# Performance work log

Hardware: AMD Instinct MI355X
Metric: run time of the kernel (lower is better)

## Reference

```python
import math
import jax
import jax.numpy as jnp
from jax import lax


D_MODEL = 1024
BATCH = 32
SEQ = 2048
DEPTH = 2

N_A = DEPTH // 2
N_B = DEPTH - N_A
CONV_W = 3
D_FF = 2816
N_HEADS = 16
N_KV_GROUPS = 4
HPG = N_HEADS // N_KV_GROUPS
HEAD_DIM = 64
CMP_LEN = 32
CMP_STRIDE = 16
CMP_HIDDEN = 128
SLC_LEN = 64
N_SEL = 16
WINDOW = 512
Q_BLOCK = 128
BAND = WINDOW + Q_BLOCK
N_BUCKETS = 32
MAX_DISTANCE = 128
N_KV_SLOTS = 6
EPS = 1e-6
NEG = -1e30


def rmsnorm(x, g):
    xf = x.astype(jnp.float32)
    y = xf * lax.rsqrt(jnp.mean(xf * xf, axis=-1, keepdims=True) + EPS)
    return (y * g.astype(jnp.float32)).astype(x.dtype)


def causal_dwconv(u, w):
    s = u.shape[1]
    up = jnp.pad(u, ((0, 0), (CONV_W - 1, 0), (0, 0)))
    return sum(up[:, k:k + s] * w[k] for k in range(CONV_W))


def rel_bucket(dist):
    max_exact = N_BUCKETS // 2
    d = jnp.maximum(dist, 0)
    df = jnp.maximum(d, 1).astype(jnp.float32)
    large = max_exact + (jnp.log(df / max_exact) / math.log(MAX_DISTANCE / max_exact)
                         * (N_BUCKETS - max_exact)).astype(jnp.int32)
    return jnp.where(d < max_exact, d, jnp.minimum(large, N_BUCKETS - 1))


def short_conv_mixer(h, w_in, conv_w, w_out):
    bg, cg, v = jnp.split(h @ w_in, 3, axis=-1)
    return (bg * causal_dwconv(cg * v, conv_w)) @ w_out


def conv_ffn(h, w_up, conv_w, w_down):
    u = causal_dwconv(h @ w_up, conv_w)
    a, g = jnp.split(u, 2, axis=-1)
    return (jax.nn.silu(a) * g) @ w_down


def nsa_shared_kv(s, w_kv, cmp_pe, cmp_w1, cmp_b1, cmp_w2):
    b, n, _ = s.shape
    kv = (s @ w_kv).reshape(b, n, N_KV_SLOTS, N_KV_GROUPS, HEAD_DIM)
    n_c = (n - CMP_LEN) // CMP_STRIDE + 1
    n_s = n // SLC_LEN
    idx = (jnp.arange(n_c) * CMP_STRIDE)[:, None] + jnp.arange(CMP_LEN)[None, :]

    def compress(tok, j):
        blk = tok[:, idx] + cmp_pe[j][None, None, :, None, :]
        blk = blk.transpose(0, 1, 3, 2, 4).reshape(b, n_c, N_KV_GROUPS, CMP_LEN * HEAD_DIM)
        return jax.nn.gelu(blk @ cmp_w1[j] + cmp_b1[j]) @ cmp_w2[j]

    k_cmp = compress(kv[:, :, 0], 0)
    v_cmp = compress(kv[:, :, 1], 1)
    k_slc = kv[:, :, 2].reshape(b, n_s, SLC_LEN, N_KV_GROUPS, HEAD_DIM)
    v_slc = kv[:, :, 3].reshape(b, n_s, SLC_LEN, N_KV_GROUPS, HEAD_DIM)
    pad = ((0, 0), (WINDOW, 0), (0, 0), (0, 0))
    k_win = jnp.pad(kv[:, :, 4], pad)
    v_win = jnp.pad(kv[:, :, 5], pad)
    return (k_cmp, v_cmp, k_slc, v_slc, k_win, v_win)


def nsa_query_block(q, gate, qs, k_cmp, v_cmp, k_slc, v_slc, k_win, v_win, rel_bias, overlap):
    t_len = q.shape[0]
    n_c = k_cmp.shape[0]
    n_s = k_slc.shape[0]
    n_sel = min(N_SEL, n_s)
    garr = jnp.arange(N_KV_GROUPS)
    tb = rel_bias.astype(jnp.float32).reshape(N_BUCKETS, N_KV_GROUPS, HPG)
    qg = (q * HEAD_DIM ** -0.5).reshape(t_len, N_KV_GROUPS, HPG, HEAD_DIM).transpose(1, 2, 0, 3)
    t_pos = qs + jnp.arange(t_len)

    c_end = jnp.arange(n_c) * CMP_STRIDE + (CMP_LEN - 1)
    dist_c = t_pos[:, None] - c_end[None, :]
    mask_c = dist_c >= 0
    bias_c = tb[rel_bucket(dist_c)].transpose(2, 3, 0, 1)
    s_c = jnp.einsum('ghtd,cgd->ghtc', qg, k_cmp).astype(jnp.float32) + bias_c
    p_c = jax.nn.softmax(jnp.where(mask_c, s_c, NEG), axis=-1) * mask_c
    o_c = jnp.einsum('ghtc,cgd->ghtd', p_c.astype(v_cmp.dtype), v_cmp)

    imp = jnp.einsum('ghtc,cs->gts', p_c, overlap)
    cur = t_pos // SLC_LEN
    jb = jnp.arange(n_s)[None, :]
    forced = (jb == 0) | (jb == cur[:, None]) | (jb == cur[:, None] - 1)
    score = jnp.where(forced, jnp.inf, jnp.where(jb <= cur[:, None], imp, -jnp.inf))
    _, sel = lax.top_k(score, n_sel)
    key_pos = sel[..., None] * SLC_LEN + jnp.arange(SLC_LEN)
    dist_s = t_pos[None, :, None, None] - key_pos
    mask_s = dist_s >= 0
    ks = k_slc.transpose(2, 0, 1, 3)[garr[:, None, None], sel]
    vs = v_slc.transpose(2, 0, 1, 3)[garr[:, None, None], sel]
    bias_s = jnp.moveaxis(tb[rel_bucket(dist_s), garr[:, None, None, None]], -1, 1)
    s_s = jnp.einsum('ghtd,gtnld->ghtnl', qg, ks).astype(jnp.float32) + bias_s
    s_s = jnp.where(mask_s[:, None], s_s, NEG)
    p_s = jax.nn.softmax(s_s.reshape(N_KV_GROUPS, HPG, t_len, -1), axis=-1).reshape(s_s.shape)
    o_s = jnp.einsum('ghtnl,gtnld->ghtd', p_s.astype(vs.dtype), vs)

    kw = lax.dynamic_slice_in_dim(k_win, qs, BAND, axis=0)
    vw = lax.dynamic_slice_in_dim(v_win, qs, BAND, axis=0)
    key_pos_w = qs - WINDOW + jnp.arange(BAND)
    dist_w = t_pos[:, None] - key_pos_w[None, :]
    mask_w = (dist_w >= 0) & (dist_w < WINDOW) & (key_pos_w[None, :] >= 0)
    bias_w = tb[rel_bucket(dist_w)].transpose(2, 3, 0, 1)
    s_w = jnp.einsum('ghtd,kgd->ghtk', qg, kw).astype(jnp.float32) + bias_w
    p_w = jax.nn.softmax(jnp.where(mask_w, s_w, NEG), axis=-1)
    o_w = jnp.einsum('ghtk,kgd->ghtd', p_w.astype(vw.dtype), vw)

    g = gate.reshape(t_len, N_KV_GROUPS, HPG, 3).transpose(1, 2, 0, 3)
    o = g[..., 0:1] * o_c + g[..., 1:2] * o_s + g[..., 2:3] * o_w
    return o.transpose(2, 0, 1, 3).reshape(t_len, N_HEADS * HEAD_DIM)


def nsa_mixer(h, w_qg, w_o, kv, rel_bias):
    b, n, _ = h.shape
    k_cmp, v_cmp, k_slc, v_slc, k_win, v_win = kv
    n_c = k_cmp.shape[1]
    n_s = k_slc.shape[1]
    nq = n // Q_BLOCK
    c_start = jnp.arange(n_c)[:, None] * CMP_STRIDE
    s_start = jnp.arange(n_s)[None, :] * SLC_LEN
    overlap = ((c_start < s_start + SLC_LEN) & (c_start + CMP_LEN > s_start)).astype(jnp.float32)
    hd = N_HEADS * HEAD_DIM
    qg = h @ w_qg
    q = qg[..., :hd].reshape(b * nq, Q_BLOCK, N_HEADS, HEAD_DIM)
    gate = jax.nn.sigmoid(qg[..., hd:]).reshape(b * nq, Q_BLOCK, N_HEADS, 3)
    b_idx = jnp.repeat(jnp.arange(b), nq)
    q_start = jnp.tile(jnp.arange(nq) * Q_BLOCK, b)

    def step(args):
        qb, gb, bi, qs = args
        return nsa_query_block(qb, gb, qs, k_cmp[bi], v_cmp[bi], k_slc[bi], v_slc[bi],
                               k_win[bi], v_win[bi], rel_bias, overlap)

    o = lax.map(step, (q, gate, b_idx, q_start))
    return o.reshape(b, n, hd) @ w_o


def setup_inputs(seed: int = 0) -> dict:
    key = jax.random.key(seed)
    k = jax.random.split(key, 20)

    def nrm(kk, shape, scale):
        return jax.random.normal(kk, shape, jnp.float32) * scale

    def gain(kk, shape):
        return 1.0 + 0.02 * jax.random.normal(kk, shape, jnp.float32)

    d, f, hd = D_MODEL, D_FF, N_HEADS * HEAD_DIM
    return {
        'x': nrm(k[0], (BATCH, SEQ, d), 1.0),
        'mix_norm': gain(k[1], (DEPTH, d)),
        'a_w_in': nrm(k[2], (N_A, d, 3 * d), d ** -0.5),
        'a_conv': nrm(k[3], (N_A, CONV_W, d), CONV_W ** -0.5),
        'a_w_out': nrm(k[4], (N_A, d, d), d ** -0.5),
        'ffn_norm': gain(k[5], (DEPTH, d)),
        'ffn_up': nrm(k[6], (DEPTH, d, 2 * f), d ** -0.5),
        'ffn_conv': nrm(k[7], (DEPTH, CONV_W, 2 * f), CONV_W ** -0.5),
        'ffn_down': nrm(k[8], (DEPTH, f, d), f ** -0.5),
        'kv_norm': gain(k[9], (d,)),
        'w_kv': nrm(k[10], (d, N_KV_SLOTS * N_KV_GROUPS * HEAD_DIM), d ** -0.5),
        'cmp_pe': nrm(k[11], (2, CMP_LEN, HEAD_DIM), 0.1),
        'cmp_w1': nrm(k[12], (2, CMP_LEN * HEAD_DIM, CMP_HIDDEN), (CMP_LEN * HEAD_DIM) ** -0.5),
        'cmp_b1': nrm(k[13], (2, CMP_HIDDEN), 0.02),
        'cmp_w2': nrm(k[14], (2, CMP_HIDDEN, HEAD_DIM), CMP_HIDDEN ** -0.5),
        'b_w_qg': nrm(k[15], (N_B, d, hd + 3 * N_HEADS), d ** -0.5),
        'b_w_o': nrm(k[16], (N_B, hd, d), hd ** -0.5),
        'rel_bias': nrm(k[17], (N_BUCKETS, N_HEADS), 0.5),
        'final_norm': gain(k[18], (d,)),
    }


def reference(x, mix_norm, a_w_in, a_conv, a_w_out, ffn_norm, ffn_up, ffn_conv, ffn_down,
              kv_norm, w_kv, cmp_pe, cmp_w1, cmp_b1, cmp_w2, b_w_qg, b_w_o, rel_bias, final_norm):
    kv = None
    for layer in range(DEPTH):
        if layer < N_A:
            i = layer
            x = x + short_conv_mixer(rmsnorm(x, mix_norm[layer]), a_w_in[i], a_conv[i], a_w_out[i])
        else:
            i = layer - N_A
            if layer == N_A:
                kv = nsa_shared_kv(rmsnorm(x, kv_norm), w_kv, cmp_pe, cmp_w1, cmp_b1, cmp_w2)
            x = x + nsa_mixer(rmsnorm(x, mix_norm[layer]), b_w_qg[i], b_w_o[i], kv, rel_bias)
        x = x + conv_ffn(rmsnorm(x, ffn_norm[layer]), ffn_up[layer], ffn_conv[layer], ffn_down[layer])
    return rmsnorm(x, final_norm)
```

## Files before the change

kernel.hip:

```cpp
#include <hip/hip_runtime.h>
#include <hip/hip_cooperative_groups.h>
#include <cstdio>
namespace cg = cooperative_groups;

#define LAS __attribute__((address_space(3)))
typedef unsigned short bf16_t;
typedef short bf16x8 __attribute__((ext_vector_type(8)));
typedef float f32x4 __attribute__((ext_vector_type(4)));
typedef float f32x2 __attribute__((ext_vector_type(2)));
typedef unsigned u32x4 __attribute__((ext_vector_type(4)));
typedef unsigned u32x2 __attribute__((ext_vector_type(2)));

constexpr int NB = 32, SEQ = 2048, DM = 1024, DFF = 2816, MROWS = NB * SEQ;
constexpr int NKV = 1536, NQG = 1072, NKVQG = 2816, NCMP = 127;
constexpr int NTHREADS = 512;
constexpr int LDS_BYTES = 147456 + 16;

constexpr size_t WS_WIN = 0;
constexpr size_t WS_WOUT = WS_WIN + (size_t)3072 * 1024 * 2;
constexpr size_t WS_WUP0 = WS_WOUT + (size_t)1024 * 1024 * 2;
constexpr size_t WS_WUP1 = WS_WUP0 + (size_t)5632 * 1024 * 2;
constexpr size_t WS_WDN0 = WS_WUP1 + (size_t)5632 * 1024 * 2;
constexpr size_t WS_WDN1 = WS_WDN0 + (size_t)1024 * 2816 * 2;
constexpr size_t WS_WKVQG = WS_WDN1 + (size_t)1024 * 2816 * 2;
constexpr size_t WS_WO = WS_WKVQG + (size_t)2816 * 1024 * 2;
constexpr size_t WS_W1T = WS_WO + (size_t)1024 * 1024 * 2;
constexpr size_t WS_B1F = WS_W1T + (size_t)2 * 256 * 2048 * 2;
constexpr size_t WS_HB = 56ull << 20;
constexpr size_t WS_BIG = WS_HB + (size_t)MROWS * 1024 * 2;
constexpr size_t WS_KV = WS_BIG;
constexpr size_t WS_Q = WS_BIG + (size_t)MROWS * NKV * 2;
constexpr size_t WS_Y = WS_BIG + (size_t)MROWS * DFF * 2;
constexpr size_t WS_RAW = WS_Y + (size_t)MROWS * 1024 * 2;
constexpr size_t WS_GATE = WS_RAW + (size_t)16384 * 5632 * 2;
constexpr size_t WS_KCMP = WS_GATE + (size_t)MROWS * 48 * 4;
constexpr size_t WS_RS = WS_KCMP + (size_t)2 * 32 * 128 * 4 * 64 * 4;
constexpr size_t WS_KCB = WS_RS + (size_t)MROWS * 4;
constexpr size_t WS_HID = WS_KCB + (size_t)2 * 32 * 128 * 4 * 64 * 2;
constexpr size_t WS_SSP = WS_HID + (size_t)2 * 16384 * 128 * 4;
constexpr size_t WS_BAR = WS_SSP + (size_t)MROWS * 16 * 4;
constexpr size_t WS_END = WS_BAR + 16384;

__device__ __forceinline__ float bf2f(bf16_t b) { return __uint_as_float(((unsigned)b) << 16); }
__device__ __forceinline__ bf16_t f2bf(float f) { unsigned u = __float_as_uint(f); u += 0x7fffu + ((u >> 16) & 1u); return (bf16_t)(u >> 16); }
__device__ __forceinline__ unsigned cvt_pk_bf16(float lo, float hi) { unsigned r; asm volatile("v_cvt_pk_bf16_f32 %0, %1, %2" : "=v"(r) : "v"(lo), "v"(hi)); return r; }
__device__ __forceinline__ float wave_sum(float v) { for (int o = 32; o >= 1; o >>= 1) v += __shfl_xor(v, o); return v; }
__device__ __forceinline__ float wave_max(float v) { for (int o = 32; o >= 1; o >>= 1) v = fmaxf(v, __shfl_xor(v, o)); return v; }

__device__ __forceinline__ float gelu_tanh(float x) { const float u = 0.7978845608028654f * (x + 0.044715f * x * x * x); return 0.5f * x * (1.0f + tanhf(u)); }
// ... 47 lines not shown
    static constexpr bool PERM = true;
    const float* ssp; bf16_t* kv; bf16_t* q; float* gate;
    __device__ __forceinline__ void operator()(f32x4 (&acc)[2][2][4][2], const Unit& u, int ui, int wr, int wc, int fr, int fq) const {
        const int row0 = u.pm * BM + wr * 64 + fr, cin = wc * 32 + 8 * fq;
#pragma unroll
        for (int ai = 0; ai < 2; ++ai)
#pragma unroll
            for (int m = 0; m < 4; ++m) { const int row = row0 + ai * HALF + m * 16; const float s = row_scale16(ssp, row, fq);
#pragma unroll
                for (int bj = 0; bj < 2; ++bj) { f32x4 v0 = acc[ai][bj][m][0] * s, v1 = acc[ai][bj][m][1] * s; const int col = cin + bj * HALF;
                    if (u.pn < 6) { u32x4 w; w.x = cvt_pk_bf16(v0[0], v0[1]); w.y = cvt_pk_bf16(v0[2], v0[3]); w.z = cvt_pk_bf16(v1[0], v1[1]); w.w = cvt_pk_bf16(v1[2], v1[3]);
                        *(u32x4*)(kv + (size_t)row * NKV + u.pn * BM + col) = w; }
                    else if (u.pn < 10) { v0 *= 0.125f; v1 *= 0.125f; u32x4 w; w.x = cvt_pk_bf16(v0[0], v0[1]); w.y = cvt_pk_bf16(v0[2], v0[3]); w.z = cvt_pk_bf16(v1[0], v1[1]); w.w = cvt_pk_bf16(v1[2], v1[3]);
                        *(u32x4*)(q + (size_t)row * DM + (u.pn - 6) * BM + col) = w; }
                    else if (col < 48) { f32x4 g0, g1;
#pragma unroll
                        for (int j = 0; j < 4; ++j) { g0[j] = 1.0f / (1.0f + __expf(-v0[j])); g1[j] = 1.0f / (1.0f + __expf(-v1[j])); }
                        *(f32x4*)(gate + (size_t)row * 48 + col) = g0; *(f32x4*)(gate + (size_t)row * 48 + col + 4) = g1; } } }
    }
};

struct ChainOrder {
    int nP, nchain_x, G8, xcd, slot; bool live;
    __device__ void init(int nP_, int G, int c) { nP = nP_; G8 = G / 8; xcd = c % 8; slot = c / 8; nchain_x = (NB / 8) * nP; live = c < 8 * G8; }
    __device__ bool next(int i, Unit& u) const {
        const int ci = i >> 3, w = i & 7, Lx = ci * G8 + slot; if (!live || Lx >= nchain_x) return false;
        const int seq = (Lx & 3) * 8 + xcd; u.pn = Lx >> 2; u.pm = seq * 8 + w; return true; }
};
template <int CTRL> __device__ __forceinline__ float dppf(float old, float src) {
    return __builtin_bit_cast(float, __builtin_amdgcn_update_dpp(__builtin_bit_cast(int, old), __builtin_bit_cast(int, src), CTRL, 0xf, 0xf, false)); }

template <int MODE, bool SSP> struct EpiConvPair {
    static constexpr bool PERM = true;
    const float* rs; const float* cw; int cw_ld, goff; bf16_t* O; int ldo; LAS float* exch;
    __device__ __forceinline__ void operator()(f32x4 (&acc)[2][2][4][2], const Unit& u, int ui, int wr, int wc, int fr, int fq) const {
        const int row0 = u.pm * BM + wr * 64 + 4 * fr, lcol = wc * 32 + 8 * fq;
#pragma unroll
        for (int ai = 0; ai < 2; ++ai)
#pragma unroll
            for (int m = 0; m < 4; ++m) { const float sc = SSP ? row_scale16(rs, row0 + ai * HALF + m, fq) : rs[row0 + ai * HALF + m];
#pragma unroll
                for (int n = 0; n < 2; ++n) { if (MODE == 0) { acc[ai][0][m][n] *= sc; acc[ai][1][m][n] *= sc; } else acc[ai][0][m][n] = (acc[ai][0][m][n] * sc) * (acc[ai][1][m][n] * sc); } }
        LAS float* ex = exch + (ui & 1) * 2048;
        if (fr == 15) {
#pragma unroll
            for (int ai = 0; ai < 2; ++ai)
#pragma unroll
                for (int r = 0; r < 2; ++r) { LAS float* p = ex + ((ai * 2 + wr) * 2 + r) * 256 + lcol;
                    *(LAS f32x4*)p = acc[ai][0][2 + r][0]; *(LAS f32x4*)(p + 4) = acc[ai][0][2 + r][1];
                    if (MODE == 0) { *(LAS f32x4*)(p + 128) = acc[ai][1][2 + r][0]; *(LAS f32x4*)(p + 132) = acc[ai][1][2 + r][1]; } } }
        asm volatile("s_waitcnt lgkmcnt(0)" ::: "memory"); __builtin_amdgcn_s_barrier(); asm volatile("" ::: "memory"); __builtin_amdgcn_s_barrier(); asm volatile("" ::: "memory");
        const int f = u.pn * HALF + lcol;
        u32x2 keep[2][4];
#pragma unroll
        for (int n = 0; n < 2; ++n) {
            f32x4 wa[3], wg[3];
#pragma unroll
            for (int k = 0; k < 3; ++k) { wa[k] = *(const f32x4*)(cw + (size_t)k * cw_ld + f + 4 * n); if (MODE == 0) wg[k] = *(const f32x4*)(cw + (size_t)k * cw_ld + goff + f + 4 * n); }
#pragma unroll
            for (int ai = 0; ai < 2; ++ai) {
                const int blk = ai * 2 + wr;
                f32x4 ba2 = (f32x4){0.f, 0.f, 0.f, 0.f}, ba3 = ba2, bg2 = ba2, bg3 = ba2;
                const LAS float* src = nullptr;
                if (blk > 0) src = ex + (blk - 1) * 512; else if ((u.pm & 7) != 0) src = exch + ((ui & 1) ^ 1) * 2048 + 3 * 512;
                if (src != nullptr) { const LAS float* p = src + lcol + 4 * n; ba2 = *(const LAS f32x4*)p; ba3 = *(const LAS f32x4*)(p + 256);
                    if (MODE == 0) { bg2 = *(const LAS f32x4*)(p + 128); bg3 = *(const LAS f32x4*)(p + 256 + 128); } }
                float o[4][4];
#pragma unroll
                for (int j = 0; j < 4; ++j) {
                    const float v0 = acc[ai][0][0][n][j], v1 = acc[ai][0][1][n][j], v2 = acc[ai][0][2][n][j], v3 = acc[ai][0][3][n][j];
                    const float p2 = dppf<0x111>(ba2[j], v2), p3 = dppf<0x111>(ba3[j], v3);
                    const float w0 = wa[0][j], w1 = wa[1][j], w2 = wa[2][j];
                    float y[4] = {w2 * v0 + w1 * p3 + w0 * p2, w2 * v1 + w1 * v0 + w0 * p3, w2 * v2 + w1 * v1 + w0 * v0, w2 * v3 + w1 * v2 + w0 * v1};
                    if (MODE == 0) {
                        const float g0 = acc[ai][1][0][n][j], g1 = acc[ai][1][1][n][j], g2 = acc[ai][1][2][n][j], g3 = acc[ai][1][3][n][j];
                        const float q2 = dppf<0x111>(bg2[j], g2), q3 = dppf<0x111>(bg3[j], g3);
                        const float x0 = wg[0][j], x1 = wg[1][j], x2 = wg[2][j];
                        const float z[4] = {x2 * g0 + x1 * q3 + x0 * q2, x2 * g1 + x1 * g0 + x0 * q3, x2 * g2 + x1 * g1 + x0 * g0, x2 * g3 + x1 * g2 + x0 * g1};
#pragma unroll
                        for (int m = 0; m < 4; ++m) o[m][j] = y[m] * __builtin_amdgcn_rcpf(1.0f + __expf(-y[m])) * z[m];
                    } else {
#pragma unroll
                        for (int m = 0; m < 4; ++m) o[m][j] = y[m];
                    }
                }
#pragma unroll
                for (int m = 0; m < 4; ++m) { u32x2 w; w.x = cvt_pk_bf16(o[m][0], o[m][1]); w.y = cvt_pk_bf16(o[m][2], o[m][3]);
                    if (n == 0) keep[ai][m] = w;
                    else { u32x4 w4; w4.x = keep[ai][m].x; w4.y = keep[ai][m].y; w4.z = w.x; w4.w = w.y; __builtin_nontemporal_store(w4, (u32x4*)(O + (size_t)(row0 + ai * HALF + m) * ldo + f)); } }
            }
            __builtin_amdgcn_sched_barrier(0);
        }
    }
};
struct EpiCmpHidden {
    static constexpr bool PERM = true;
    const float* b1f; float* H;
    __device__ __forceinline__ void operator()(f32x4 (&acc)[2][2][4][2], const Unit& u, int ui, int wr, int wc, int fr, int fq) const {
        const int row0 = u.pm * BM + wr * 64 + fr, col = wc * 32 + 8 * fq;
        const f32x4 b0 = *(const f32x4*)(b1f + u.pn * 128 + col), b1 = *(const f32x4*)(b1f + u.pn * 128 + col + 4);
#pragma unroll
        for (int ai = 0; ai < 2; ++ai)
#pragma unroll
            for (int m = 0; m < 4; ++m) { const int row = row0 + ai * HALF + m * 16; f32x4 v0 = acc[ai][0][m][0] + b0, v1 = acc[ai][0][m][1] + b1;
#pragma unroll
                for (int j = 0; j < 4; ++j) { v0[j] = gelu_tanh(v0[j]); v1[j] = gelu_tanh(v1[j]); }
                float* hp = H + ((size_t)u.pn * 16384 + row) * 128 + col; *(f32x4*)hp = v0; *(f32x4*)(hp + 4) = v1; }
    }
};
struct EpiMulB {
    static constexpr bool PERM = true;
    const float* rs; const bf16_t* other; bf16_t* Yo;
    __device__ __forceinline__ void operator()(f32x4 (&acc)[2][2][4][2], const Unit& u, int ui, int wr, int wc, int fr, int fq) const {
        const int row0 = u.pm * BM + wr * 64 + fr, col0 = u.pn * BM + wc * 32 + 8 * fq;
#pragma unroll
        for (int ai = 0; ai < 2; ++ai)
#pragma unroll
            for (int m = 0; m < 4; ++m) { const int row = row0 + ai * HALF + m * 16; const float sc = rs[row];
#pragma unroll
                for (int bj = 0; bj < 2; ++bj) { const size_t o = (size_t)row * DM + col0 + bj * HALF; const bf16x8 ov = *(const bf16x8*)(other + o);
                    const f32x4 v0 = acc[ai][bj][m][0] * sc, v1 = acc[ai][bj][m][1] * sc; u32x4 w;
                    w.x = cvt_pk_bf16(v0[0] * bf2f((bf16_t)ov[0]), v0[1] * bf2f((bf16_t)ov[1])); w.y = cvt_pk_bf16(v0[2] * bf2f((bf16_t)ov[2]), v0[3] * bf2f((bf16_t)ov[3]));
                    w.z = cvt_pk_bf16(v1[0] * bf2f((bf16_t)ov[4]), v1[1] * bf2f((bf16_t)ov[5])); w.w = cvt_pk_bf16(v1[2] * bf2f((bf16_t)ov[6]), v1[3] * bf2f((bf16_t)ov[7]));
                    *(u32x4*)(Yo + o) = w; } }
    }
};

template <class Epi, class Sched>
__device__ __forceinline__ void gemm_phase(LAS unsigned char* lds, const Gemm g, const Sched& S, const Epi& E) {
    int tid_ = threadIdx.x; asm volatile("" : "+v"(tid_));
    const int tid = tid_, wid = __builtin_amdgcn_readfirstlane(tid >> 6), lane = tid & 63, wr = wid >> 2, wc = wid & 3, fr = lane & 15, fq = lane >> 4;
    const int K = g.K, nt = K / BK;
    unsigned voffA[2], voffB[2];
#pragma unroll
    for (int i = 0; i < 2; ++i) { int R, C; stage_rc(tid * 16 + i * 8192, R, C); const int Rb = Epi::PERM ? ((R & ~31) + perm32(R & 31)) : R;
        const int Ra = g.aperm ? ((R & ~63) | ((R & 15) << 2) | ((R >> 4) & 3)) : R;
        voffA[i] = g.amode ? (unsigned)((R >> 2) * (16 * NKV) + (R & 3) * 64 + C) * 2u : (unsigned)(Ra * K + C) * 2u; voffB[i] = (unsigned)(Rb * K + C) * 2u; }
    const size_t kstep = (size_t)(BK * 2), hstep = (size_t)HALF * K * 2, tstep = 2 * hstep;
    const size_t akstep = g.a_kstep, ahstep = g.a_hstep, atstep = g.a_tstep;
    const unsigned ldsw = (unsigned)wid * 1024u;
    const int aoff = lds_byte(wr * 64 + fr, fq * 8), boff = lds_byte(wc * 32 + fr, fq * 8);
#define PG8_SA(b, h) (((b) * 2 + (h)) * HTB)
#define PG8_SB(b, h) ((4 + (b) * 2 + (h)) * HTB)
#define PG8_STAGE(bufoff, gbase, voff) do { _Pragma("unroll") for (int _i = 0; _i < 2; ++_i) \
        __builtin_amdgcn_global_load_lds((const unsigned*)((const char*)(gbase) + (voff)[_i]), (LAS unsigned*)(lds + (bufoff) + ldsw + _i * 8192), 16, 0, 0); } while (0)
#define PG8_LDA(dst, b, h) do { _Pragma("unroll") for (int m = 0; m < 4; ++m) _Pragma("unroll") for (int k = 0; k < 2; ++k) dst[m][k] = *(const LAS bf16x8*)(lds + PG8_SA(b, h) + aoff + m * 2048 + k * 1024); } while (0)
#define PG8_LDB(dst, b, h) do { _Pragma("unroll") for (int n = 0; n < 2; ++n) _Pragma("unroll") for (int k = 0; k < 2; ++k) dst[n][k] = *(const LAS bf16x8*)(lds + PG8_SB(b, h) + boff + n * 2048 + k * 1024); } while (0)
#define PG8_MMA(ai, bj, At, Bt) do { __builtin_amdgcn_s_setprio(1); _Pragma("unroll") for (int m = 0; m < 4; ++m) _Pragma("unroll") for (int n = 0; n < 2; ++n) _Pragma("unroll") for (int k = 0; k < 2; ++k) \
        acc[ai][bj][m][n] = __builtin_amdgcn_mfma_f32_16x16x32_bf16(Bt[n][k], At[m][k], acc[ai][bj][m][n], 0, 0, 0); __builtin_amdgcn_s_setprio(0); } while (0)
#define PG8_WAIT_V(n) asm volatile("s_waitcnt vmcnt(" #n ")" ::: "memory")
#define PG8_WAIT_L(n) asm volatile("s_waitcnt lgkmcnt(" #n ")" ::: "memory")
#define PG8_BAR __builtin_amdgcn_s_barrier()
#define PG8_SCHED __builtin_amdgcn_sched_barrier(0)
    Unit cur, nxt; int ui = 0;
    if (!S.next(0, cur)) return;
    f32x4 acc[2][2][4][2];
#pragma unroll
    for (int a = 0; a < 2; ++a)
#pragma unroll
        for (int b = 0; b < 2; ++b)
#pragma unroll
            for (int m = 0; m < 4; ++m)
#pragma unroll
                for (int n = 0; n < 2; ++n) acc[a][b][m][n] = (f32x4){0.f, 0.f, 0.f, 0.f};
    bf16x8 At[4][2], B0[2][2], B1[2][2];
    const char* cA = (const char*)g.A + (size_t)cur.pm * atstep + (size_t)cur.pn * g.a_pnstep; const char* cB = (const char*)g.Bt + (size_t)cur.pn * tstep;
    PG8_STAGE(PG8_SB(0, 0), cB, voffB); PG8_STAGE(PG8_SA(0, 0), cA, voffA); PG8_STAGE(PG8_SB(0, 1), cB + hstep, voffB); PG8_STAGE(PG8_SA(0, 1), cA + ahstep, voffA);
    if (wr == 1) PG8_BAR;
    PG8_WAIT_V(4); PG8_BAR;
    PG8_STAGE(PG8_SB(1, 0), cB + kstep, voffB); PG8_STAGE(PG8_SA(1, 0), cA + akstep, voffA); PG8_STAGE(PG8_SB(1, 1), cB + hstep + kstep, voffB);
    PG8_WAIT_V(6); PG8_BAR;
    for (;;) {
        const bool has_next = S.next(ui + 1, nxt);
        const char* nA = has_next ? (const char*)g.A + (size_t)nxt.pm * atstep + (size_t)nxt.pn * g.a_pnstep : cA; const char* nB = has_next ? (const char*)g.Bt + (size_t)nxt.pn * tstep : cB;
        for (int t = 0; t < nt; t += 2) {
            const bool last = (t == nt - 2);
            const char* a1 = cA + (size_t)(t + 1) * akstep;
            const char* a2 = last ? nA : cA + (size_t)(t + 2) * akstep; const char* b2 = last ? nB : cB + (size_t)(t + 2) * kstep;
            const char* a3 = a2 + akstep; const char* b3 = b2 + kstep;
            PG8_LDB(B0, 0, 0); PG8_SCHED; PG8_LDA(At, 0, 0); PG8_STAGE(PG8_SA(1, 1), a1 + ahstep, voffA);
            PG8_WAIT_L(8); PG8_BAR; PG8_WAIT_L(0); PG8_MMA(0, 0, At, B0); PG8_BAR; PG8_SCHED;
            PG8_LDB(B1, 0, 1); PG8_STAGE(PG8_SB(0, 0), b2, voffB);
            PG8_BAR; PG8_WAIT_L(0); PG8_MMA(0, 1, At, B1); PG8_BAR;
            PG8_LDA(At, 0, 1); PG8_STAGE(PG8_SA(0, 0), a2, voffA);
            PG8_BAR; PG8_WAIT_L(0); PG8_MMA(1, 0, At, B0); PG8_BAR; PG8_SCHED;
            PG8_STAGE(PG8_SB(0, 1), b2 + hstep, voffB);
            PG8_WAIT_V(6); PG8_BAR; PG8_MMA(1, 1, At, B1); PG8_BAR;
            PG8_LDB(B0, 1, 0); PG8_SCHED; PG8_LDA(At, 1, 0); PG8_STAGE(PG8_SA(0, 1), a2 + ahstep, voffA);
            PG8_WAIT_L(8); PG8_BAR; PG8_WAIT_L(0); PG8_MMA(0, 0, At, B0); PG8_BAR; PG8_SCHED;
            PG8_LDB(B1, 1, 1); PG8_STAGE(PG8_SB(1, 0), b3, voffB);
            PG8_BAR; PG8_WAIT_L(0); PG8_MMA(0, 1, At, B1); PG8_BAR;
            PG8_LDA(At, 1, 1); PG8_STAGE(PG8_SA(1, 0), a3, voffA);
            PG8_BAR; PG8_WAIT_L(0); PG8_MMA(1, 0, At, B0); PG8_BAR; PG8_SCHED;
            PG8_STAGE(PG8_SB(1, 1), b3 + hstep, voffB);
            PG8_WAIT_V(6); PG8_BAR; PG8_MMA(1, 1, At, B1); PG8_BAR;
        }
        E(acc, cur, ui, wr, wc, fr, fq);
        if (!has_next) break;
#pragma unroll
        for (int a = 0; a < 2; ++a)
#pragma unroll
            for (int b = 0; b < 2; ++b)
#pragma unroll
                for (int m = 0; m < 4; ++m)
#pragma unroll
                    for (int n = 0; n < 2; ++n) acc[a][b][m][n] = (f32x4){0.f, 0.f, 0.f, 0.f};
        cur = nxt; cA = nA; cB = nB; ++ui;
    }
    PG8_WAIT_V(0);
    if (wr == 0) PG8_BAR;
    PG8_BAR;
#undef PG8_SA
#undef PG8_SB
#undef PG8_STAGE
#undef PG8_LDA
#undef PG8_LDB
#undef PG8_MMA
#undef PG8_WAIT_V
#undef PG8_WAIT_L
#undef PG8_BAR
#undef PG8_SCHED
}
}

struct TrJob { const float* W0; int ld0, n0; const float* W1; int ld1, n1; const float* g0; const float* g1; int mode, pb0, pb1; bf16_t* Wt; int K, Nout; };
__device__ __forceinline__ TrJob get_job(int j, const Args& a) {
    unsigned char* ws = a.ws; TrJob t{}; t.W1 = nullptr; t.ld1 = 0; t.n1 = 0; t.g0 = nullptr; t.g1 = nullptr; t.mode = 0; t.pb0 = 0; t.pb1 = 0;
    switch (j) {
    case 0: t.W0 = a.in[2]; t.ld0 = 3072; t.n0 = 0; t.g0 = a.in[1]; t.mode = 1; t.pb0 = 1024; t.pb1 = 2048; t.Wt = (bf16_t*)(ws + WS_WIN); t.K = 1024; t.Nout = 2048; break;
    case 1: t.W0 = a.in[2]; t.ld0 = 3072; t.n0 = 1024; t.g0 = a.in[1]; t.Wt = (bf16_t*)(ws + WS_WIN) + (size_t)2048 * 1024; t.K = 1024; t.Nout = 1024; break;
// ... 80 lines not shown
        asm volatile("s_waitcnt lgkmcnt(0)" ::: "memory");
        float o = 0.f;
#pragma unroll 8
        for (int n = 0; n < 128; ++n) o += hrow[n] * w2s[(j * 128 + n) * 64 + lane];
        kcb[(size_t)r * 64 + lane] = (i == 127) ? (bf16_t)0 : f2bf(o);
        asm volatile("s_waitcnt lgkmcnt(0)" ::: "memory");
    }
    __syncthreads();
}
__device__ __forceinline__ int rel_bucket(int d) { if (d < 16) return d; const int l = 16 + (int)(logf((float)d / 16.0f) / 2.0794415416798357f * 16.0f); return l < 31 ? l : 31; }

typedef float f32x16 __attribute__((ext_vector_type(16)));
typedef short s16x4 __attribute__((ext_vector_type(4)));
typedef __bf16 bf16x2_t __attribute__((ext_vector_type(2)));
#define MFMA32(a, b, c) __builtin_amdgcn_mfma_f32_32x32x16_bf16((a), (b), (c), 0, 0, 0)
constexpr int TP = 144, TILE_B = 64 * TP;
constexpr int TABN = 336;
constexpr int AT_IMP = 4 * TILE_B, AT_SELM = AT_IMP + 4 * 64 * 33 * 4, AT_BTAB = AT_SELM + 256, AT_BUCK = AT_BTAB + TABN * 16, AT_OUT = AT_BUCK + 512, AT_END = AT_OUT + 8 * 8192;
constexpr float LOG2E = 1.4426950408889634f;
__device__ __forceinline__ unsigned pk2(float a, float b) { const f32x2 v = {a, b}; return __builtin_bit_cast(unsigned, __builtin_convertvector(v, bf16x2_t)); }
__device__ __forceinline__ int crow16(int i) { return (i & 3) + 8 * (i >> 2); }

__device__ __forceinline__ float xor32f(float v, int xaddr) { return __builtin_bit_cast(float, __builtin_amdgcn_ds_bpermute(xaddr, __builtin_bit_cast(int, v))); }
template <int CTRL> __device__ __forceinline__ unsigned dppu(unsigned v) { return (unsigned)__builtin_amdgcn_update_dpp(0, (int)v, CTRL, 0xf, 0xf, true); }
struct AttnState { f32x16 O[2]; float m, l; int xaddr; };

template <int BR, bool PASS2>
__device__ __forceinline__ void attn_block(LAS unsigned char* lds, int Kt, int Vt, int kpos0, bool selbit, const bf16x8 (&qf)[4], AttnState& st, int hh, int tq, int lane,
                                           float inv, LAS float* improw, float& eprev, int blk, bool win) {
    const int h = lane >> 5, l31 = lane & 31;
    const int tq0 = __builtin_amdgcn_readfirstlane(tq - l31);
    if (BR != 0) { if (tq0 + 31 < kpos0) return; if (win && tq0 - (kpos0 + 63) >= 512) return; }
    f32x16 S[2];
    {   bf16x8 kf[2][4];
#pragma unroll
        for (int kb = 0; kb < 2; ++kb)
#pragma unroll
            for (int s = 0; s < 4; ++s) kf[kb][s] = *(const LAS bf16x8*)(lds + Kt + (32 * kb + l31) * TP + (16 * s + 8 * h) * 2);
#pragma unroll
        for (int kb = 0; kb < 2; ++kb)
#pragma unroll
            for (int i = 0; i < 16; ++i) S[kb][i] = 0.f;
        __builtin_amdgcn_s_setprio(1);
#pragma unroll
        for (int s = 0; s < 4; ++s)
#pragma unroll
            for (int kb = 0; kb < 2; ++kb) S[kb] = MFMA32(kf[kb][s], qf[s], S[kb]);
        __builtin_amdgcn_s_setprio(0);
    }
    const LAS float* btab = (const LAS float*)(lds + AT_BTAB);
    const bool fast = (BR != 0) && (tq0 - (kpos0 + 63) >= 113) && (!win || (tq0 + 31 - kpos0) <= 511);
    float mx = -INFINITY, cb = 0.f; const bool okl = (BR == 1) ? (selbit || win) : true;
    const bool nearp = (BR == 1) && !fast && (tq0 + 31 - kpos0) <= 271;
    if (fast) { cb = btab[(127 + 64) * 4 + hh]; float mr = S[0][0];
#pragma unroll
        for (int kb = 0; kb < 2; ++kb)
#pragma unroll
            for (int i = 0; i < 16; ++i) mr = fmaxf(mr, S[kb][i]);
        mx = okl ? __builtin_fmaf(mr, LOG2E, cb) : -INFINITY;
    } else if (nearp) {
        const LAS float* tb = btab + (tq - kpos0 - 4 * h + 64 - 59) * 4 + hh;
#pragma unroll
        for (int kb = 0; kb < 2; ++kb)
#pragma unroll
            for (int i0 = 0; i0 < 16; i0 += 8) { float bv[8];
#pragma unroll
                for (int e = 0; e < 8; ++e) bv[e] = tb[(59 - 32 * kb - crow16(i0 + e)) * 4];
                __builtin_amdgcn_sched_barrier(0);
#pragma unroll
                for (int e = 0; e < 8; ++e) { const float v = __builtin_fmaf(S[kb][i0 + e], LOG2E, bv[e]); S[kb][i0 + e] = v; mx = fmaxf(mx, v); }
                __builtin_amdgcn_sched_barrier(0); }
        mx = okl ? mx : -INFINITY;
    } else {
#pragma unroll
        for (int kb = 0; kb < 2; ++kb)
#pragma unroll
            for (int i0 = 0; i0 < 16; i0 += 8) {
                float bv[8]; float pen[8];
#pragma unroll
                for (int e = 0; e < 8; ++e) { const int i = i0 + e; const int kidx = kpos0 + 32 * kb + 4 * h + crow16(i); const int dist = tq - ((BR == 0) ? (16 * kidx + 31) : kidx);
                    const int dc = dist < -1 ? -1 : (dist > 127 ? 127 : dist);
// ... 207 lines not shown
    asm volatile("s_waitcnt vmcnt(0)" ::: "memory");
    __syncthreads();
    if (threadIdx.x == 0) {
        unsigned* bar = b.bar;
        __builtin_amdgcn_s_waitcnt(0);
        unsigned nloc = b.st[0], nx = b.st[1];
        if (nloc == 0u) { xcd_barrier_complete(bar, b.x, nloc, nx); b.st[0] = nloc; b.st[1] = nx; }
        const unsigned old = xb_add(&bar[XB_XSUB(b.x)], 1u);
        const unsigned gen = old / nloc;
        if (old + 1u == (gen + 1u) * nloc) {
            __builtin_amdgcn_fence(__ATOMIC_RELEASE, "agent");
            asm volatile("s_waitcnt vmcnt(0)" ::: "memory");
            const unsigned og = xb_add(&bar[XB_TOP], 1u);
            const unsigned tg = og / nx;
            if (og + 1u == (tg + 1u) * nx) xb_add(&bar[XB_TOPGEN], 1u);
            else XB_SPIN(xb_ld(&bar[XB_TOPGEN]) == tg, bar);
            __builtin_amdgcn_fence(__ATOMIC_ACQUIRE, "agent");
            xb_add(&bar[XB_XGEN(b.x)], 1u);
            asm volatile("s_waitcnt vmcnt(0)" ::: "memory");
        } else {
            XB_SPIN(xb_ld(&bar[XB_XGEN(b.x)]) == gen, bar);
            __builtin_amdgcn_fence(__ATOMIC_ACQUIRE, "agent");
            asm volatile("s_waitcnt vmcnt(0)" ::: "memory");
        }
    }
    __syncthreads();
}

enum { PH_WPREP = 0, PH_XPREP, PH_INCV, PH_INB, PH_OUTPROJ, PH_UP0, PH_DN0, PH_KVQG, PH_CMP, PH_CMP2, PH_ATTN, PH_WO, PH_UP1, PH_DN1, PH_FINAL, PH_COUNT };

__global__ void __launch_bounds__(NTHREADS, 2) mk_fwd(Args a) {
    extern __shared__ __attribute__((aligned(16))) unsigned char lds_raw[];
    LAS unsigned char* lds = (LAS unsigned char*)lds_raw;
    LAS float* exch = (LAS float*)(lds + 131072);
    unsigned char* ws = a.ws;
    const int G = gridDim.x, bx = blockIdx.x;
    const float* x_in = a.in[0]; float* xo = a.out;
    bf16_t* HB = (bf16_t*)(ws + WS_HB); bf16_t* ACT = (bf16_t*)(ws + WS_BIG); bf16_t* Y = (bf16_t*)(ws + WS_Y); bf16_t* CVC = (bf16_t*)(ws + WS_RAW);
    float* RS = (float*)(ws + WS_RS); float* SSP = (float*)(ws + WS_SSP);
    const int lo = a.ph_lo, hi = a.ph_hi;
#define IN(k) (lo <= (k) && (k) < hi)
    volatile LAS unsigned* xst = (volatile LAS unsigned*)(lds + 147456);
    if (threadIdx.x < 4) xst[threadIdx.x] = 0u;
    __syncthreads();
    const XcdBarrier xbar = xcd_barrier_post((unsigned*)(ws + WS_BAR), xst);
#define SEAM(k) do { if (IN(k) && IN((k) + 1)) xcd_barrier(xbar); } while (0)
    if (hi < 0) cg::this_grid().sync();

    if (IN(PH_WPREP)) wprep_phase(a, lds);
    if (IN(PH_XPREP)) rowstat_phase(x_in, HB, RS, 0, MROWS);
    SEAM(PH_XPREP);
    if (IN(PH_INCV)) { pg8::Gemm g = pg8::dense(HB, (const bf16_t*)(ws + WS_WIN), MROWS, 2048, 1024); g.aperm = 1; pg8::ChainOrder S; S.init(8, G, bx);
        pg8::EpiConvPair<1, false> E{RS, a.in[3], DM, 0, CVC, DM, exch}; pg8::gemm_phase(lds, g, S, E); }
    SEAM(PH_INCV);
    if (IN(PH_INB)) { const pg8::Gemm g = pg8::dense(HB, (const bf16_t*)(ws + WS_WIN) + (size_t)2048 * 1024, MROWS, 1024, 1024); pg8::StaticOrder S; S.init(MROWS, 1024, G, bx);
        pg8::EpiMulB E{RS, CVC, Y}; pg8::gemm_phase(lds, g, S, E); }
    SEAM(PH_INB);
    if (IN(PH_OUTPROJ)) { const pg8::Gemm g = pg8::dense(Y, (const bf16_t*)(ws + WS_WOUT), MROWS, 1024, 1024); pg8::StaticOrder S; S.init(MROWS, 1024, G, bx);
        pg8::EpiResid<true, false> E{x_in, HB, nullptr, SSP}; pg8::gemm_phase(lds, g, S, E); }
    SEAM(PH_OUTPROJ);
    if (IN(PH_UP0)) { pg8::Gemm g = pg8::dense(HB, (const bf16_t*)(ws + WS_WUP0), MROWS, 5632, 1024); g.aperm = 1; pg8::ChainOrder S; S.init(22, G, bx);
        pg8::EpiConvPair<0, true> E{SSP, a.in[7], 5632, DFF, ACT, DFF, exch}; pg8::gemm_phase(lds, g, S, E); }
    SEAM(PH_UP0);
    if (IN(PH_DN0)) { const pg8::Gemm g = pg8::dense(ACT, (const bf16_t*)(ws + WS_WDN0), MROWS, 1024, 2816); pg8::StaticOrder S; S.init(MROWS, 1024, G, bx);
        pg8::EpiResid<false, false> E{nullptr, HB, nullptr, SSP}; pg8::gemm_phase(lds, g, S, E); }
    SEAM(PH_DN0);
    if (IN(PH_KVQG)) { const pg8::Gemm g = pg8::dense(HB, (const bf16_t*)(ws + WS_WKVQG), MROWS, NKVQG, 1024); pg8::StaticOrder S; S.init(MROWS, NKVQG, G, bx);
        pg8::EpiKVQG E{SSP, (bf16_t*)(ws + WS_KV), (bf16_t*)(ws + WS_Q), (float*)(ws + WS_GATE)}; pg8::gemm_phase(lds, g, S, E); }
    SEAM(PH_KVQG);
    if (IN(PH_CMP)) { pg8::Gemm g = pg8::dense((const bf16_t*)(ws + WS_KV), (const bf16_t*)(ws + WS_W1T), 16384, 512, 2048);
        g.amode = 1; g.a_kstep = (size_t)NKV * 2; g.a_hstep = (size_t)32 * 16 * NKV * 2; g.a_tstep = (size_t)1024 * NKV * 2; g.a_pnstep = 512;
        pg8::StaticOrder S; S.init(16384, 512, G, bx); pg8::EpiCmpHidden E{(const float*)(ws + WS_B1F), (float*)(ws + WS_HID)}; pg8::gemm_phase(lds, g, S, E); }
    SEAM(PH_CMP);
    if (IN(PH_CMP2)) compress_out_phase(a, lds);
    SEAM(PH_CMP2);
    if (IN(PH_ATTN)) attn_mfma_phase(a, lds);
    SEAM(PH_ATTN);
    if (IN(PH_WO)) { const pg8::Gemm g = pg8::dense(Y, (const bf16_t*)(ws + WS_WO), MROWS, 1024, 1024); pg8::StaticOrder S; S.init(MROWS, 1024, G, bx);
        pg8::EpiResid<false, false> E{nullptr, HB, nullptr, SSP}; pg8::gemm_phase(lds, g, S, E); }
    SEAM(PH_WO);
    if (IN(PH_UP1)) { pg8::Gemm g = pg8::dense(HB, (const bf16_t*)(ws + WS_WUP1), MROWS, 5632, 1024); g.aperm = 1; pg8::ChainOrder S; S.init(22, G, bx);
        pg8::EpiConvPair<0, true> E{SSP, a.in[7] + 3 * 5632, 5632, DFF, ACT, DFF, exch}; pg8::gemm_phase(lds, g, S, E); }
    SEAM(PH_UP1);
    if (IN(PH_DN1)) { const pg8::Gemm g = pg8::dense(ACT, (const bf16_t*)(ws + WS_WDN1), MROWS, 1024, 2816); pg8::StaticOrder S; S.init(MROWS, 1024, G, bx);
        pg8::EpiResid<false, false> E{nullptr, HB, nullptr, SSP}; pg8::gemm_phase(lds, g, S, E); }
    SEAM(PH_DN1);
    if (IN(PH_FINAL)) final_phase(xo, HB, SSP, a.in[18], 0, MROWS);
#undef IN
#undef SEAM
}

extern "C" void kernel_launch(void* const* d_in, const int* in_sizes, int n_in, void* d_out, int out_size, void* d_ws, size_t ws_size, hipStream_t stream) {
    static int grid = 0;
    if (grid == 0) {
        if (n_in != 19 || ws_size < WS_END) { fprintf(stderr, "kernel_launch: unexpected shapes (n_in %d, ws %zu < %zu)\n", n_in, ws_size, (size_t)WS_END); grid = -1; return; }
        int dev = 0, cus = 0;
        (void)hipGetDevice(&dev); (void)hipDeviceGetAttribute(&cus, hipDeviceAttributeMultiprocessorCount, dev);
        if (hipFuncSetAttribute((const void*)mk_fwd, hipFuncAttributeMaxDynamicSharedMemorySize, LDS_BYTES) != hipSuccess) { fprintf(stderr, "kernel_launch: hipFuncSetAttribute failed\n"); grid = -1; return; }
        int per_cu = 0;
        if (hipOccupancyMaxActiveBlocksPerMultiprocessor(&per_cu, (const void*)mk_fwd, NTHREADS, LDS_BYTES) != hipSuccess || per_cu < 1) per_cu = 1;
        (void)hipGetLastError();
        grid = (cus > 0 ? cus : 256) * per_cu;
    }
    if (grid < 0) return;
    Args a{};
    for (int i = 0; i < 19; ++i) a.in[i] = (const float*)d_in[i];
    a.out = (float*)d_out; a.ws = (unsigned char*)d_ws;
    (void)hipMemsetAsync((unsigned char*)d_ws + WS_BAR, 0, 16384, stream);
    a.ph_lo = 0; a.ph_hi = PH_COUNT;
    void* kargs[] = {&a};
    hipError_t e = hipLaunchCooperativeKernel((const void*)mk_fwd, dim3(grid), dim3(NTHREADS), kargs, LDS_BYTES, stream);
    if (e != hipSuccess) fprintf(stderr, "cooperative launch failed: %s (grid %d)\n", hipGetErrorString(e), grid);
}
```

Baseline: 5.152 ms.

## Prefetch conv-epilogue weights and row scales into LDS for the next tile

The conv-pair GEMM epilogue now issues global loads for the next tile's depthwise-conv weights and row-norm partial sums during the current epilogue. It reduces the sums to per-row scales and stores them in a double-buffered LDS cache, so the epilogue reads LDS instead of global memory. This adds 8 KB of LDS per block and extra registers held across the epilogue. The attention QK^T loop is also restructured to load K fragments inline rather than all up front, and the priority hints around it are removed.

```diff
diff --git a/kernel.hip b/kernel.hip
--- a/kernel.hip
+++ b/kernel.hip
@@ -1,6 +1,7 @@
 #include <hip/hip_runtime.h>
 #include <hip/hip_cooperative_groups.h>
 #include <cstdio>
+#include <type_traits>
 namespace cg = cooperative_groups;
 
 #define LAS __attribute__((address_space(3)))
@@ -14,7 +15,7 @@
 constexpr int NB = 32, SEQ = 2048, DM = 1024, DFF = 2816, MROWS = NB * SEQ;
 constexpr int NKV = 1536, NQG = 1072, NKVQG = 2816, NCMP = 127;
 constexpr int NTHREADS = 512;
-constexpr int LDS_BYTES = 147456 + 16;
+constexpr int EPC_OFF = 147456 + 16, LDS_BYTES = EPC_OFF + 8192;
 
 constexpr size_t WS_WIN = 0;
 constexpr size_t WS_WOUT = WS_WIN + (size_t)3072 * 1024 * 2;
@@ -128,13 +129,30 @@
 
 template <int MODE, bool SSP> struct EpiConvPair {
     static constexpr bool PERM = true;
-    const float* rs; const float* cw; int cw_ld, goff; bf16_t* O; int ldo; LAS float* exch;
-    __device__ __forceinline__ void operator()(f32x4 (&acc)[2][2][4][2], const Unit& u, int ui, int wr, int wc, int fr, int fq) const {
-        const int row0 = u.pm * BM + wr * 64 + 4 * fr, lcol = wc * 32 + 8 * fq;
+    const float* rs; const float* cw; int cw_ld, goff; bf16_t* O; int ldo; LAS float* exch; LAS float* cache;
+    struct Pref { f32x4 w; f32x4 p0, p1; };
+    __device__ __forceinline__ void issue(const Unit& nu, Pref& r) const {
+        const int tid = threadIdx.x; r.w = (f32x4){0.f, 0.f, 0.f, 0.f};
+        if (tid < (MODE == 0 ? 192 : 96)) { const int tt = tid >> 5, type = tt / 3, tap = tt % 3; r.w = *(const f32x4*)(cw + (size_t)tap * cw_ld + type * goff + nu.pn * HALF + (tid & 31) * 4); }
+        const size_t row = (size_t)nu.pm * BM + (tid >> 1);
+        if (SSP) { r.p0 = *(const f32x4*)(rs + row * 16 + 8 * (tid & 1)); r.p1 = *(const f32x4*)(rs + row * 16 + 8 * (tid & 1) + 4); } else { r.p0 = (f32x4){rs[row], 0.f, 0.f, 0.f}; r.p1 = r.p0; }
+    }
+    __device__ __forceinline__ void commit(int par, const Pref& r) const {
+        const int tid = threadIdx.x; LAS float* c = cache + par * 1024;
+        if (tid < (MODE == 0 ? 192 : 96)) *(LAS f32x4*)(c + (tid >> 5) * 128 + (tid & 31) * 4) = r.w;
+        float sc;
+        if (SSP) { float ss = ((r.p0[0] + r.p0[1]) + (r.p0[2] + r.p0[3])) + ((r.p1[0] + r.p1[1]) + (r.p1[2] + r.p1[3])); ss += dppf<0xB1>(0.f, ss); sc = rsqrtf(ss * (1.0f / DM) + 1e-6f); } else sc = r.p0[0];
+        if ((tid & 1) == 0) c[768 + (tid >> 1)] = sc;
+    }
+    __device__ __forceinline__ void pre(const Unit& u) const { Pref r; issue(u, r); commit(0, r); }
+    __device__ __forceinline__ void run(f32x4 (&acc)[2][2][4][2], const Unit& u, int ui, int wr, int wc, int fr, int fq, bool has_next, const Unit& nu) const {
+        Pref pf; if (has_next) issue(nu, pf);
+        const LAS float* cc = cache + (ui & 1) * 1024;
+        const int row0 = u.pm * BM + wr * 64 + 4 * fr, lcol = wc * 32 + 8 * fq, lrow0 = wr * 64 + 4 * fr;
 #pragma unroll
         for (int ai = 0; ai < 2; ++ai)
 #pragma unroll
-            for (int m = 0; m < 4; ++m) { const float sc = SSP ? row_scale16(rs, row0 + ai * HALF + m, fq) : rs[row0 + ai * HALF + m];
+            for (int m = 0; m < 4; ++m) { const float sc = cc[768 + lrow0 + ai * HALF + m];
 #pragma unroll
                 for (int n = 0; n < 2; ++n) { if (MODE == 0) { acc[ai][0][m][n] *= sc; acc[ai][1][m][n] *= sc; } else acc[ai][0][m][n] = (acc[ai][0][m][n] * sc) * (acc[ai][1][m][n] * sc); } }
         LAS float* ex = exch + (ui & 1) * 2048;
@@ -152,7 +170,7 @@
         for (int n = 0; n < 2; ++n) {
             f32x4 wa[3], wg[3];
 #pragma unroll
-            for (int k = 0; k < 3; ++k) { wa[k] = *(const f32x4*)(cw + (size_t)k * cw_ld + f + 4 * n); if (MODE == 0) wg[k] = *(const f32x4*)(cw + (size_t)k * cw_ld + goff + f + 4 * n); }
+            for (int k = 0; k < 3; ++k) { wa[k] = *(const LAS f32x4*)(cc + k * 128 + lcol + 4 * n); if (MODE == 0) wg[k] = *(const LAS f32x4*)(cc + (3 + k) * 128 + lcol + 4 * n); }
 #pragma unroll
             for (int ai = 0; ai < 2; ++ai) {
                 const int blk = ai * 2 + wr;
@@ -187,8 +205,11 @@
             }
             __builtin_amdgcn_sched_barrier(0);
         }
+        if (has_next) commit((ui & 1) ^ 1, pf);
     }
 };
+template <class T, class = void> struct has_pre : std::false_type {};
+template <class T> struct has_pre<T, std::void_t<decltype(&T::pre)>> : std::true_type {};
 struct EpiCmpHidden {
     static constexpr bool PERM = true;
     const float* b1f; float* H;
@@ -250,6 +271,7 @@
 #define PG8_SCHED __builtin_amdgcn_sched_barrier(0)
     Unit cur, nxt; int ui = 0;
     if (!S.next(0, cur)) return;
+    if constexpr (has_pre<Epi>::value) E.pre(cur);
     f32x4 acc[2][2][4][2];
 #pragma unroll
     for (int a = 0; a < 2; ++a)
@@ -291,7 +313,7 @@
             PG8_STAGE(PG8_SB(1, 1), b3 + hstep, voffB);
             PG8_WAIT_V(6); PG8_BAR; PG8_MMA(1, 1, At, B1); PG8_BAR;
         }
-        E(acc, cur, ui, wr, wc, fr, fq);
+        if constexpr (has_pre<Epi>::value) E.run(acc, cur, ui, wr, wc, fr, fq, has_next, nxt); else E(acc, cur, ui, wr, wc, fr, fq);
         if (!has_next) break;
 #pragma unroll
         for (int a = 0; a < 2; ++a)
@@ -438,21 +460,12 @@
     const int tq0 = __builtin_amdgcn_readfirstlane(tq - l31);
     if (BR != 0) { if (tq0 + 31 < kpos0) return; if (win && tq0 - (kpos0 + 63) >= 512) return; }
     f32x16 S[2];
-    {   bf16x8 kf[2][4];
-#pragma unroll
-        for (int kb = 0; kb < 2; ++kb)
-#pragma unroll
-            for (int s = 0; s < 4; ++s) kf[kb][s] = *(const LAS bf16x8*)(lds + Kt + (32 * kb + l31) * TP + (16 * s + 8 * h) * 2);
-#pragma unroll
-        for (int kb = 0; kb < 2; ++kb)
-#pragma unroll
-            for (int i = 0; i < 16; ++i) S[kb][i] = 0.f;
-        __builtin_amdgcn_s_setprio(1);
-#pragma unroll
-        for (int s = 0; s < 4; ++s)
-#pragma unroll
-            for (int kb = 0; kb < 2; ++kb) S[kb] = MFMA32(kf[kb][s], qf[s], S[kb]);
-        __builtin_amdgcn_s_setprio(0);
+#pragma unroll
+    for (int kb = 0; kb < 2; ++kb) {
+#pragma unroll
+        for (int i = 0; i < 16; ++i) S[kb][i] = 0.f;
+#pragma unroll
+        for (int s = 0; s < 4; ++s) { const bf16x8 kf = *(const LAS bf16x8*)(lds + Kt + (32 * kb + l31) * TP + (16 * s + 8 * h) * 2); S[kb] = MFMA32(kf, qf[s], S[kb]); }
     }
     const LAS float* btab = (const LAS float*)(lds + AT_BTAB);
     const bool fast = (BR != 0) && (tq0 - (kpos0 + 63) >= 113) && (!win || (tq0 + 31 - kpos0) <= 511);
@@ -726,7 +739,7 @@
 __global__ void __launch_bounds__(NTHREADS, 2) mk_fwd(Args a) {
     extern __shared__ __attribute__((aligned(16))) unsigned char lds_raw[];
     LAS unsigned char* lds = (LAS unsigned char*)lds_raw;
-    LAS float* exch = (LAS float*)(lds + 131072);
+    LAS float* exch = (LAS float*)(lds + 131072); LAS float* epc = (LAS float*)(lds + EPC_OFF);
     unsigned char* ws = a.ws;
     const int G = gridDim.x, bx = blockIdx.x;
     const float* x_in = a.in[0]; float* xo = a.out;
@@ -745,7 +758,7 @@
     if (IN(PH_XPREP)) rowstat_phase(x_in, HB, RS, 0, MROWS);
     SEAM(PH_XPREP);
     if (IN(PH_INCV)) { pg8::Gemm g = pg8::dense(HB, (const bf16_t*)(ws + WS_WIN), MROWS, 2048, 1024); g.aperm = 1; pg8::ChainOrder S; S.init(8, G, bx);
-        pg8::EpiConvPair<1, false> E{RS, a.in[3], DM, 0, CVC, DM, exch}; pg8::gemm_phase(lds, g, S, E); }
+        pg8::EpiConvPair<1, false> E{RS, a.in[3], DM, 0, CVC, DM, exch, epc}; pg8::gemm_phase(lds, g, S, E); }
     SEAM(PH_INCV);
     if (IN(PH_INB)) { const pg8::Gemm g = pg8::dense(HB, (const bf16_t*)(ws + WS_WIN) + (size_t)2048 * 1024, MROWS, 1024, 1024); pg8::StaticOrder S; S.init(MROWS, 1024, G, bx);
         pg8::EpiMulB E{RS, CVC, Y}; pg8::gemm_phase(lds, g, S, E); }
@@ -754,7 +767,7 @@
         pg8::EpiResid<true, false> E{x_in, HB, nullptr, SSP}; pg8::gemm_phase(lds, g, S, E); }
     SEAM(PH_OUTPROJ);
     if (IN(PH_UP0)) { pg8::Gemm g = pg8::dense(HB, (const bf16_t*)(ws + WS_WUP0), MROWS, 5632, 1024); g.aperm = 1; pg8::ChainOrder S; S.init(22, G, bx);
-        pg8::EpiConvPair<0, true> E{SSP, a.in[7], 5632, DFF, ACT, DFF, exch}; pg8::gemm_phase(lds, g, S, E); }
+        pg8::EpiConvPair<0, true> E{SSP, a.in[7], 5632, DFF, ACT, DFF, exch, epc}; pg8::gemm_phase(lds, g, S, E); }
     SEAM(PH_UP0);
     if (IN(PH_DN0)) { const pg8::Gemm g = pg8::dense(ACT, (const bf16_t*)(ws + WS_WDN0), MROWS, 1024, 2816); pg8::StaticOrder S; S.init(MROWS, 1024, G, bx);
         pg8::EpiResid<false, false> E{nullptr, HB, nullptr, SSP}; pg8::gemm_phase(lds, g, S, E); }
@@ -774,7 +787,7 @@
         pg8::EpiResid<false, false> E{nullptr, HB, nullptr, SSP}; pg8::gemm_phase(lds, g, S, E); }
     SEAM(PH_WO);
     if (IN(PH_UP1)) { pg8::Gemm g = pg8::dense(HB, (const bf16_t*)(ws + WS_WUP1), MROWS, 5632, 1024); g.aperm = 1; pg8::ChainOrder S; S.init(22, G, bx);
-        pg8::EpiConvPair<0, true> E{SSP, a.in[7] + 3 * 5632, 5632, DFF, ACT, DFF, exch}; pg8::gemm_phase(lds, g, S, E); }
+        pg8::EpiConvPair<0, true> E{SSP, a.in[7] + 3 * 5632, 5632, DFF, ACT, DFF, exch, epc}; pg8::gemm_phase(lds, g, S, E); }
     SEAM(PH_UP1);
     if (IN(PH_DN1)) { const pg8::Gemm g = pg8::dense(ACT, (const bf16_t*)(ws + WS_WDN1), MROWS, 1024, 2816); pg8::StaticOrder S; S.init(MROWS, 1024, G, bx);
         pg8::EpiResid<false, false> E{nullptr, HB, nullptr, SSP}; pg8::gemm_phase(lds, g, S, E); }
```

After: 5.098 ms (median of 2 runs). No clear change (-1.0%).
